# Kernel optimization log

Hardware: AMD Instinct MI355X
Metric: run time of the kernel (lower is better)

## Reference

```python
import math
import jax
import jax.numpy as jnp
from jax import lax
import numpy as np

D_MODEL = 1024
BATCH = 16
SEQ = 4096
DEPTH = 4

CTX_LEN = 256
GRID_W = 64
D_MIX = D_MODEL
GROUP_W = D_MIX // 4
H_A = 4
HKV_A = 2
G_A = H_A // HKV_A
DH_A = GROUP_W // H_A
WINDOW = 128
BLK = 128
HY_W = GROUP_W
HY_ORDER = 2
HY_SHORT = 3
HY_BANDS = 16
HY_EMB = 1 + 2 * HY_BANDS
HY_HID = 64
HY_TARGET = 1e-2
HY_FAST = 0.3
HY_SLOW = 1.5
H_C = 4
DH_C = GROUP_W // H_C
CHUNK_C = 64
H_D = 4
DH_D = GROUP_W // (2 * H_D)
N_EXPERTS = 16
EC_CAPACITY = 2
D_EXPERT = D_MODEL
ROPE_BASE = 10000.0
EPS = 1e-6
NEG = -1e30
IN_SPLITS = (H_A * DH_A, HKV_A * DH_A, HKV_A * DH_A,
             3 * HY_W,
             H_C * DH_C, H_C * DH_C, H_C * DH_C, H_C * DH_C,
             4 * H_C,
             2 * H_D * DH_D, 2 * H_D * DH_D, 2 * H_D * DH_D)
IN_WIDTH = sum(IN_SPLITS)


def _rms(x, g):
    xf = x.astype(jnp.float32)
    y = xf * lax.rsqrt(jnp.mean(xf * xf, axis=-1, keepdims=True) + EPS)
    return y.astype(x.dtype) * g.astype(x.dtype)


def _split_cols(p):
    return jnp.split(p, np.cumsum(IN_SPLITS)[:-1].tolist(), axis=-1)


def _axial_tables(T, dh):
    rows = T // GRID_W
    r = jnp.broadcast_to(jnp.arange(rows, dtype=jnp.float32)[:, None], (rows, GRID_W)).reshape(T)
    col = jnp.broadcast_to(jnp.arange(GRID_W, dtype=jnp.float32)[None, :], (rows, GRID_W)).reshape(T)
    nf = dh // 4
    inv = ROPE_BASE ** (-jnp.arange(nf, dtype=jnp.float32) / nf)
    ang = jnp.stack([r[:, None] * inv, col[:, None] * inv], axis=1)
    return jnp.cos(ang), jnp.sin(ang)


def _rope2d(x, cos, sin):
    nf = x.shape[-1] // 4
    xr = x.reshape(*x.shape[:-1], 2, 2, nf)
    bshape = (x.shape[1],) + (1,) * (x.ndim - 3) + (2, nf)
    c = cos.reshape(bshape).astype(x.dtype)
    s = sin.reshape(bshape).astype(x.dtype)
    a, b = xr[..., 0, :], xr[..., 1, :]
    return jnp.stack([a * c - b * s, b * c + a * s], axis=-2).reshape(x.shape)


def _sink_softmax(s, sink):
    m = jnp.maximum(jnp.max(s, axis=-1, keepdims=True), sink)
    p = jnp.exp(s - m)
    return p / (jnp.sum(p, axis=-1, keepdims=True) + jnp.exp(sink - m))


def _window_gqa(qc, kc, vc, ql, kl, vl, q_gain, k_gain, sink, cos, sin, ctx_out):
    B, T = ql.shape[:2]
    S = kc.shape[1]
    nb = T // BLK
    scale = DH_A ** -0.5
    sink_hg = sink.astype(jnp.float32).reshape(HKV_A, G_A, 1, 1)
    kc = _rms(kc.reshape(B, S, HKV_A, DH_A), k_gain)
    vc = vc.reshape(B, S, HKV_A, DH_A)
    ql = _rope2d(_rms(ql.reshape(B, T, H_A, DH_A), q_gain), cos, sin)
    kl = _rope2d(_rms(kl.reshape(B, T, HKV_A, DH_A), k_gain), cos, sin)
    qb = ql.reshape(B, nb, BLK, HKV_A, G_A, DH_A)

    def windows(t):
        tp = jnp.pad(t, ((0, 0), (BLK, BLK), (0, 0), (0, 0))).reshape(B, nb + 2, BLK, HKV_A, DH_A)
        return jnp.concatenate([tp[:, :-2], tp[:, 1:-1], tp[:, 2:]], axis=2)

    kw = windows(kl)
    vw = windows(vl.reshape(B, T, HKV_A, DH_A))
    kpos = jnp.arange(-BLK, T + BLK).reshape(nb + 2, BLK)
    kpos = jnp.concatenate([kpos[:-2], kpos[1:-1], kpos[2:]], axis=1)
    qpos = jnp.arange(T).reshape(nb, BLK)
    valid = ((jnp.abs(qpos[:, :, None] - kpos[:, None, :]) <= WINDOW)
             & (kpos >= 0)[:, None, :] & (kpos < T)[:, None, :])
    s_loc = jnp.einsum('bnqhgd,bnkhd->bnhgqk', qb, kw).astype(jnp.float32) * scale
    s_loc = jnp.where(valid[None, :, None, None], s_loc, NEG)
    s_ctx = jnp.einsum('bnqhgd,bkhd->bnhgqk', qb, kc).astype(jnp.float32) * scale
    p = _sink_softmax(jnp.concatenate([s_loc, s_ctx], axis=-1), sink_hg).astype(vl.dtype)
    nk = 3 * BLK
    ol = (jnp.einsum('bnhgqk,bnkhd->bnqhgd', p[..., :nk], vw)
          + jnp.einsum('bnhgqk,bkhd->bnqhgd', p[..., nk:], vc)).reshape(B, T, H_A * DH_A)
    oc = None
    if ctx_out:
        qcg = _rms(qc.reshape(B, S, H_A, DH_A), q_gain).reshape(B, S, HKV_A, G_A, DH_A)
        sc = jnp.einsum('bqhgd,bkhd->bhgqk', qcg, kc).astype(jnp.float32) * scale
        pc = _sink_softmax(sc, sink_hg).astype(vc.dtype)
        oc = jnp.einsum('bhgqk,bkhd->bqhgd', pc, vc).reshape(B, S, H_A * DH_A)
    return oc, ol


def _hyena_spectra(L, fw1, fb1, freq, fw2, fb2, fw3):
    f32 = jnp.float32
    t = jnp.linspace(0.0, 1.0, L, dtype=f32)[:, None]
    w = 2.0 * math.pi * jnp.arange(L, dtype=f32)[:, None] / L
    bands = jnp.linspace(1e-4, HY_BANDS - 1, HY_BANDS, dtype=f32)
    z = jnp.concatenate([t, jnp.cos(bands * w), -jnp.sin(bands * w)], axis=-1)
    fr = freq.astype(f32)
    h = jnp.sin(fr * (z @ fw1.astype(f32) + fb1.astype(f32)))
    h = jnp.sin(fr * (h @ fw2.astype(f32) + fb2.astype(f32)))
    h = (h @ fw3.astype(f32)).reshape(L, 2, HY_ORDER, HY_W)
    deltas = jnp.abs(jnp.linspace(math.log(HY_TARGET) / HY_SLOW, math.log(HY_TARGET) / HY_FAST, HY_W, dtype=f32))
    h = h * jnp.exp(-t * deltas)[:, None, None, :]
    two_sided = jnp.concatenate([h[:, 0], jnp.zeros((1, HY_ORDER, HY_W), f32), jnp.flip(h[1:, 1], axis=0)], axis=0)
    two_sided = two_sided * lax.rsqrt(jnp.sum(two_sided * two_sided, axis=0, keepdims=True) + EPS)
    return jnp.fft.rfft(two_sided, axis=0)


def _fftconv(z, spec, bias):
    L = z.shape[1]
    zf = z.astype(jnp.float32)
    y = jnp.fft.irfft(jnp.fft.rfft(zf, n=2 * L, axis=1) * spec, n=2 * L, axis=1)[:, :L]
    return (y + zf * bias.astype(jnp.float32)).astype(z.dtype)


def _hyena_mixer(uc, ul, conv_w, fw1, fb1, freq, fw2, fb2, fw3, bias, ctx_out):
    def run(u):
        L = u.shape[1]
        up = jnp.pad(u, ((0, 0), (1, 1), (0, 0)))
        u = conv_w[0] * up[:, 0:L] + conv_w[1] * up[:, 1:L + 1] + conv_w[2] * up[:, 2:L + 2]
        v, x1, x2 = jnp.split(u, 3, axis=-1)
        spec = _hyena_spectra(L, fw1, fb1, freq, fw2, fb2, fw3)
        z = v
        for n, gate in enumerate((x1, x2)):
            z = gate * _fftconv(z, spec[:, n], bias[n])
        return z
    return (run(uc) if ctx_out else None), run(ul)


def _mlstm_scan(q, k, v, ig, lf, state, emit):
    B, H, T, d = q.shape
    nc = T // CHUNK_C

    def chunks(t):
        return jnp.moveaxis(t.reshape(B, H, nc, CHUNK_C, *t.shape[3:]), 2, 0)

    tril = jnp.tril(jnp.ones((CHUNK_C, CHUNK_C), dtype=bool))

    def step(carry, xs):
        C, n, m = carry
        qc, kc, vc, ic, fc = xs
        b = jnp.cumsum(fc, axis=-1)
        g_end = b[..., -1:] - b + ic
        m_new = jnp.maximum(b[..., -1] + m, jnp.max(g_end, axis=-1))
        w_prev = jnp.exp(b[..., -1] + m - m_new)
        w_tok = jnp.exp(g_end - m_new[..., None])
        C_new = w_prev[..., None, None] * C + jnp.einsum('bhs,bhse,bhsk->bhek', w_tok, vc, kc)
        n_new = w_prev[..., None] * n + jnp.einsum('bhs,bhsk->bhk', w_tok, kc)
        if not emit:
            return (C_new, n_new, m_new), None
        logw = jnp.where(tril, b[..., :, None] - b[..., None, :] + ic[..., None, :], NEG)
        inter = b + m[..., None]
        m_t = jnp.maximum(inter, jnp.max(logw, axis=-1))
        w_in = jnp.exp(inter - m_t)
        s = jnp.einsum('bhtk,bhsk->bhts', qc, kc) * jnp.exp(logw - m_t[..., None])
        num = w_in[..., None] * jnp.einsum('bhek,bhtk->bhte', C, qc) + jnp.einsum('bhts,bhse->bhte', s, vc)
        den = w_in * jnp.einsum('bhk,bhtk->bht', n, qc) + jnp.sum(s, axis=-1)
        h = num / jnp.maximum(jnp.abs(den), jnp.exp(-m_t))[..., None]
        return (C_new, n_new, m_new), h

    carry, hs = lax.scan(step, state, tuple(chunks(t) for t in (q, k, v, ig, lf)))
    if not emit:
        return None, carry
    return jnp.moveaxis(hs, 0, 2).reshape(B, H, T, d), carry


def _mlstm_mixer(pc, pl, b_gate, norm_gain, ctx_out):
    f32 = jnp.float32

    def prep(q, k, v, g):
        B, L = q.shape[:2]

        def heads(t):
            return jnp.swapaxes(t.reshape(B, L, H_C, DH_C), 1, 2).astype(f32)

        gates = jnp.moveaxis(g.reshape(B, L, 4, H_C).astype(f32) + b_gate.astype(f32), 1, -1)
        return heads(q), heads(k) * DH_C ** -0.5, heads(v), gates

    qc, kc, vc, oc_pre, gc = pc
    ql, kl, vl, ol_pre, gl = pl
    Qc, Kc, Vc, Gc = prep(qc, kc, vc, gc)
    Ql, Kl, Vl, Gl = prep(ql, kl, vl, gl)
    B = ql.shape[0]
    s0 = (jnp.zeros((B, H_C, DH_C, DH_C), f32), jnp.zeros((B, H_C, DH_C), f32), jnp.zeros((B, H_C), f32))
    lsig = jax.nn.log_sigmoid

    def flip(t):
        return jnp.flip(t, axis=2)

    hcf, sf = _mlstm_scan(Qc, Kc, Vc, Gc[:, 0], lsig(Gc[:, 2]), s0, ctx_out)
    hlf, _ = _mlstm_scan(Ql, Kl, Vl, Gl[:, 0], lsig(Gl[:, 2]), sf, True)
    hcb, sb = _mlstm_scan(flip(Qc), flip(Kc), flip(Vc), flip(Gc[:, 1]), flip(lsig(Gc[:, 3])), s0, ctx_out)
    hlb, _ = _mlstm_scan(flip(Ql), flip(Kl), flip(Vl), flip(Gl[:, 1]), flip(lsig(Gl[:, 3])), sb, True)

    def out(h, o_pre):
        B_, L = o_pre.shape[:2]
        h = jnp.swapaxes(h, 1, 2)
        o = jax.nn.sigmoid(o_pre.reshape(B_, L, H_C, DH_C).astype(f32))
        return (o * _rms(h, norm_gain)).astype(o_pre.dtype).reshape(B_, L, H_C * DH_C)

    yl = out(hlf + flip(hlb), ol_pre)
    yc = out(hcf + flip(hcb), oc_pre) if ctx_out else None
    return yc, yl


def _diff_attn(qc, kc, vc, ql, kl, vl, q_gain, k_gain, lq1, lk1, lq2, lk2, sub_gain, lam_init, cos, sin, ctx_out):
    B, T = ql.shape[:2]
    S = kc.shape[1]
    nb = T // BLK
    scale = DH_D ** -0.5
    f32 = jnp.float32
    lam = (jnp.exp(jnp.sum(lq1.astype(f32) * lk1.astype(f32)))
           - jnp.exp(jnp.sum(lq2.astype(f32) * lk2.astype(f32))) + lam_init)
    kc = _rms(kc.reshape(B, S, H_D, 2, DH_D), k_gain)
    vc = vc.reshape(B, S, H_D, 2 * DH_D)
    ql = _rope2d(_rms(ql.reshape(B, T, H_D, 2, DH_D), q_gain), cos, sin)
    kl = _rope2d(_rms(kl.reshape(B, T, H_D, 2, DH_D), k_gain), cos, sin)
    k_all = jnp.concatenate([kl, kc], axis=1)
    v_all = jnp.concatenate([vl.reshape(B, T, H_D, 2 * DH_D), vc], axis=1)

    def attend(q, k, v):
        s = jnp.einsum('bqhcd,bkhcd->bhcqk', q, k).astype(f32) * scale
        p = jax.nn.softmax(s, axis=-1)
        a = (p[:, :, 0] - lam * p[:, :, 1]).astype(v.dtype)
        return jnp.einsum('bhqk,bkhe->bqhe', a, v)

    def post(o):
# ... rest of the reference not shown
```

## Files before the change

kernel.hip:

```cpp
#include <hip/hip_runtime.h>
#include <stdint.h>
#include <stdio.h>

typedef unsigned short bf16_t;
typedef short bf16x8 __attribute__((ext_vector_type(8)));
typedef short s16x4 __attribute__((ext_vector_type(4)));
typedef float f32x4 __attribute__((ext_vector_type(4)));
typedef float f32x16 __attribute__((ext_vector_type(16)));
typedef unsigned u32x4 __attribute__((ext_vector_type(4)));
typedef unsigned u32x2 __attribute__((ext_vector_type(2)));
#define LAS __attribute__((address_space(3)))

#define NB 16
#define TL 4096
#define TCX 256
#define DM 1024
#define NROWL 65536
#define NROWC 4096
#define NROW 69632
#define PW 2304
#define INW 3088
#define NEXP 16
#define CAPL 512
#define CAPC 32
// ... 879 lines not shown
                asm volatile("" ::: "memory"); }
            const float v1 = reduce16_transpose(part, lane);
            const int jx = ((lane >> 5) & 1) * 8 + ((lane >> 4) & 1) * 4 + ((lane >> 3) & 1) * 2 + ((lane >> 2) & 1);
            if ((lane & 3) == 0) GT[(size_t)row * 16 + jx] = v1;
        }
    }
    __syncthreads();
}
struct AttnItem { int qrow0, qpos0, qcol, kcol, vcol, ycol; int nt0, krow0, kpos0, masked; int nt1, krow1; float M2, sink2, lam, postscale; const float* subgain; };
#define FA_LD 72

template <int NC>
__device__ __forceinline__ void fattn_item(const bf16_t* __restrict__ P, bf16_t* __restrict__ Y, const AttnItem& it, unsigned char* smem) {
    constexpr int KS = (NC == 2) ? 2 : 4;
    const int tid = my_tid(), lane = tid & 63, w = tid >> 6, h = lane >> 5, lq = lane & 31;
    bf16_t* Kb = (bf16_t*)smem;
    bf16_t* Vb = Kb + 2 * 64 * FA_LD;
    const LAS unsigned char* vlds = (const LAS unsigned char*)(smem) + 2 * 64 * FA_LD * 2;
    bf16x8 qf[NC][KS];
    { const bf16_t* qp = P + (size_t)(it.qrow0 + 32 * w + lq) * PW + it.qcol + 8 * h;
#pragma unroll
      for (int c = 0; c < NC; ++c)
#pragma unroll
          for (int s = 0; s < KS; ++s) qf[c][s] = *(const bf16x8*)(qp + 32 * c + 16 * s); }
    f32x16 O[NC][2]; float lsum[NC];
#pragma unroll
    for (int c = 0; c < NC; ++c) { lsum[c] = 0.f;
#pragma unroll
        for (int dt = 0; dt < 2; ++dt)
#pragma unroll
            for (int r = 0; r < 16; ++r) O[c][dt][r] = 0.f; }
    const int ntot = it.nt0 + it.nt1;
    const int ldkey = tid >> 3, ldch = tid & 7;
    const int vlane = ((4 * h + ((lane & 15) >> 2)) * FA_LD + 16 * ((lane >> 4) & 1) + 4 * (lane & 3)) * 2;
    u32x4 kreg, vreg;
    { const int krow = it.nt0 > 0 ? it.krow0 : it.krow1; const bf16_t* kp = P + (size_t)(krow + ldkey) * PW;
      kreg = *(const u32x4*)(kp + it.kcol + ldch * 8); vreg = *(const u32x4*)(kp + it.vcol + ldch * 8); }
    __syncthreads();
    *(u32x4*)(Kb + ldkey * FA_LD + ldch * 8) = kreg; *(u32x4*)(Vb + ldkey * FA_LD + ldch * 8) = vreg;
    __syncthreads();
    const int qpos = it.qpos0 + 32 * w + lq;
    for (int kt = 0; kt < ntot; ++kt) {
        const int buf = kt & 1;
        int kpos = 0; bool msk = false;
        if (kt < it.nt0) { kpos = it.kpos0 + 64 * kt; msk = it.masked != 0; }
        if (kt + 1 < ntot) { const int k2 = kt + 1; const int krow = k2 < it.nt0 ? it.krow0 + 64 * k2 : it.krow1 + 64 * (k2 - it.nt0);
            const bf16_t* kp = P + (size_t)(krow + ldkey) * PW; kreg = *(const u32x4*)(kp + it.kcol + ldch * 8); vreg = *(const u32x4*)(kp + it.vcol + ldch * 8); }
        bool skip = false;
        if (msk) { const int q0 = it.qpos0 + 32 * w; skip = (kpos > q0 + 31 + 128) || (kpos + 63 < q0 - 128); }
        if (!skip) {
            const bf16_t* kb = Kb + buf * 64 * FA_LD; const LAS unsigned char* vb = vlds + buf * 64 * FA_LD * 2 + vlane;
#pragma unroll
            for (int sub = 0; sub < 2; ++sub) {
                unsigned pk[NC][2][4];
#pragma unroll
                for (int c = 0; c < NC; ++c) {
                    f32x16 S;
#pragma unroll
                    for (int r = 0; r < 16; ++r) S[r] = -it.M2;
#pragma unroll
                    for (int s = 0; s < KS; ++s) { const bf16x8 a = *(const bf16x8*)(kb + (32 * sub + lq) * FA_LD + 32 * c + 16 * s + 8 * h);
                        S = __builtin_amdgcn_mfma_f32_32x32x16_bf16(a, qf[c][s], S, 0, 0, 0); }
                    float pv[16];
#pragma unroll
                    for (int r = 0; r < 16; ++r) { pv[r] = fast_exp2(S[r]);
                        if (NC == 1) { if (msk) { const int d = qpos - (kpos + 32 * sub + CROW(r, lane)); if (d > 128 || d < -128) pv[r] = 0.f; } } }
#pragma unroll
                    for (int r = 0; r < 16; ++r) lsum[c] += pv[r];
#pragma unroll
                    for (int s = 0; s < 2; ++s)
#pragma unroll
                        for (int jj = 0; jj < 4; ++jj) pk[c][s][jj] = pg8::cvt_pk_bf16(pv[8 * s + 2 * jj], pv[8 * s + 2 * jj + 1]);
                }
#pragma unroll
                for (int s = 0; s < 2; ++s)
#pragma unroll
                    for (int dt = 0; dt < 2; ++dt) {
                        const s16x4 lo = tr_read(vb + (32 * sub + 16 * s) * FA_LD * 2 + 64 * dt), hi = tr_read(vb + (32 * sub + 16 * s + 8) * FA_LD * 2 + 64 * dt);
                        const bf16x8 a = __builtin_shufflevector(lo, hi, 0, 1, 2, 3, 4, 5, 6, 7);
#pragma unroll
                        for (int c = 0; c < NC; ++c) { u32x4 bw; bw.x = pk[c][s][0]; bw.y = pk[c][s][1]; bw.z = pk[c][s][2]; bw.w = pk[c][s][3];
                            O[c][dt] = __builtin_amdgcn_mfma_f32_32x32x16_bf16(a, __builtin_bit_cast(bf16x8, bw), O[c][dt], 0, 0, 0); }
                    }
            }
        }
        if (kt + 1 < ntot) { bf16_t* kd = Kb + (buf ^ 1) * 64 * FA_LD; bf16_t* vd = Vb + (buf ^ 1) * 64 * FA_LD;
            *(u32x4*)(kd + ldkey * FA_LD + ldch * 8) = kreg; *(u32x4*)(vd + ldkey * FA_LD + ldch * 8) = vreg; }
        __syncthreads();
    }
    float linv[NC];
#pragma unroll
    for (int c = 0; c < NC; ++c) { const float l = lsum[c] + __shfl_xor(lsum[c], 32); linv[c] = (NC == 1) ? 1.0f / (l + fast_exp2(it.sink2 - it.M2)) : 1.0f / l; }
    bf16_t* yp = Y + (size_t)(it.qrow0 + 32 * w + lq) * DM + it.ycol + 4 * h;
    if (NC == 1) {
#pragma unroll
        for (int dt = 0; dt < 2; ++dt)
#pragma unroll
            for (int g = 0; g < 4; ++g) { u32x2 wv; wv.x = pg8::cvt_pk_bf16(O[0][dt][4 * g] * linv[0], O[0][dt][4 * g + 1] * linv[0]); wv.y = pg8::cvt_pk_bf16(O[0][dt][4 * g + 2] * linv[0], O[0][dt][4 * g + 3] * linv[0]);
                *(u32x2*)(yp + 32 * dt + 8 * g) = wv; }
    } else {
        const float a1 = it.lam * linv[NC - 1];
        float ss = 0.f;
#pragma unroll
        for (int dt = 0; dt < 2; ++dt)
#pragma unroll
            for (int r = 0; r < 16; ++r) { const float v = O[0][dt][r] * linv[0] - a1 * O[NC - 1][dt][r]; O[0][dt][r] = v; ss += v * v; }
        ss += __shfl_xor(ss, 32);
        const float rinv = rsqrtf(ss * (1.0f / 64.0f) + EPSF) * it.postscale;
        const float* sg = it.subgain + 4 * h;
#pragma unroll
        for (int dt = 0; dt < 2; ++dt)
#pragma unroll
            for (int g = 0; g < 4; ++g) { const float4 gg = *(const float4*)(sg + 32 * dt + 8 * g);
                u32x2 wv; wv.x = pg8::cvt_pk_bf16(O[0][dt][4 * g] * rinv * gg.x, O[0][dt][4 * g + 1] * rinv * gg.y); wv.y = pg8::cvt_pk_bf16(O[0][dt][4 * g + 2] * rinv * gg.z, O[0][dt][4 * g + 3] * rinv * gg.w);
                *(u32x2*)(yp + 32 * dt + 8 * g) = wv; }
    }
}


#define FD_RING 4
__device__ __forceinline__ void fattn_d_item(const bf16_t* __restrict__ P, bf16_t* __restrict__ Y, const AttnItem& it, unsigned char* smem) {
    const int tid = my_tid(), lane = tid & 63, w = tid >> 6, h = lane >> 5, lq = lane & 31;
    bf16_t* ring = (bf16_t*)smem;
    const LAS unsigned char* rlds = (const LAS unsigned char*)smem;
    constexpr int TB = 64 * FA_LD * 2;
    bf16x8 qf[2][2];
    { const bf16_t* qp = P + (size_t)(it.qrow0 + 32 * w + lq) * PW + it.qcol + 8 * h;
#pragma unroll
      for (int c = 0; c < 2; ++c)
#pragma unroll
          for (int s = 0; s < 2; ++s) qf[c][s] = *(const bf16x8*)(qp + 32 * c + 16 * s); }
    f32x16 O[2][2]; float lsum[2] = {0.f, 0.f};
#pragma unroll
    for (int c = 0; c < 2; ++c)
#pragma unroll
        for (int dt = 0; dt < 2; ++dt)
#pragma unroll
            for (int r = 0; r < 16; ++r) O[c][dt][r] = 0.f;
    const int ntot = it.nt0 + it.nt1;
    const int ldkey = tid >> 3, ldch = tid & 7;
    const int vlane = ((4 * h + ((lane & 15) >> 2)) * FA_LD + 16 * ((lane >> 4) & 1) + 4 * (lane & 3)) * 2;
    const int klane = (lq * FA_LD + 8 * h) * 2;
#define FD_TROW(k) ((k) < it.nt0 ? it.krow0 + 64 * (k) : it.krow1 + 64 * ((k) - it.nt0))
#define FD_GLOAD(k) do { const bf16_t* kp_ = P + (size_t)(FD_TROW(k) + ldkey) * PW; kreg = *(const u32x4*)(kp_ + it.kcol + ldch * 8); vreg = *(const u32x4*)(kp_ + it.vcol + ldch * 8); } while (0)
#define FD_LSTORE(k) do { bf16_t* d_ = ring + (size_t)((k) & (FD_RING - 1)) * 2 * 64 * FA_LD + ldkey * FA_LD + ldch * 8; *(u32x4*)d_ = kreg; *(u32x4*)(d_ + 64 * FA_LD) = vreg; } while (0)
    u32x4 kreg, vreg;
    __syncthreads();
    FD_GLOAD(0); FD_LSTORE(0);
    if (ntot > 1) { FD_GLOAD(1); FD_LSTORE(1); }
    __syncthreads();
    f32x16 zero16;
#pragma unroll
    for (int r = 0; r < 16; ++r) zero16[r] = 0.f;
    f32x16 S;
    { const LAS unsigned char* kb = rlds + klane;
      S = __builtin_amdgcn_mfma_f32_32x32x16_bf16(*(const LAS bf16x8*)(kb), qf[0][0], zero16, 0, 0, 0);
      S = __builtin_amdgcn_mfma_f32_32x32x16_bf16(*(const LAS bf16x8*)(kb + 32), qf[0][1], S, 0, 0, 0); }
    unsigned pkp[2][4];
#pragma unroll
    for (int s = 0; s < 2; ++s)
#pragma unroll
        for (int j = 0; j < 4; ++j) pkp[s][j] = 0u;
    for (int kt = 0; kt < ntot; ++kt) {
        if (kt + 2 < ntot) FD_GLOAD(kt + 2);
        const LAS unsigned char* cb = rlds + (size_t)(kt & (FD_RING - 1)) * 2 * TB;
        const LAS unsigned char* nb = rlds + (size_t)((kt + 1) & (FD_RING - 1)) * 2 * TB;
        const LAS unsigned char* pb = rlds + (size_t)((kt + FD_RING - 1) & (FD_RING - 1)) * 2 * TB;
#pragma unroll
        for (int u = 0; u < 4; ++u) {
            const int c = u & 1;
            const int nsub = ((u + 1) & 3) >> 1, nc = (u + 1) & 1;
            const int psub = ((u + 3) & 3) >> 1, pc = (u + 3) & 1;
            const LAS unsigned char* ka = ((u < 3) ? cb : nb) + klane + (32 * nsub) * FA_LD * 2 + 64 * nc;
            const LAS unsigned char* va = ((u > 0) ? cb : pb) + TB + vlane + (32 * psub) * FA_LD * 2;
            const bf16x8 kf0 = *(const LAS bf16x8*)(ka), kf1 = *(const LAS bf16x8*)(ka + 32);
            bf16x8 vf[2][2];
#pragma unroll
            for (int s = 0; s < 2; ++s)
#pragma unroll
                for (int dt = 0; dt < 2; ++dt) { const s16x4 lo = tr_read(va + (16 * s) * FA_LD * 2 + 64 * dt), hi = tr_read(va + (16 * s + 8) * FA_LD * 2 + 64 * dt);
                    vf[s][dt] = __builtin_shufflevector(lo, hi, 0, 1, 2, 3, 4, 5, 6, 7); }
            __builtin_amdgcn_sched_barrier(0);
            unsigned pkc[2][4];
#pragma unroll
            for (int s = 0; s < 2; ++s) {
                float pv[8];
#pragma unroll
                for (int j = 0; j < 8; ++j) pv[j] = fast_exp2(S[8 * s + j]);
                lsum[c] += ((pv[0] + pv[1]) + (pv[2] + pv[3])) + ((pv[4] + pv[5]) + (pv[6] + pv[7]));
#pragma unroll
                for (int jj = 0; jj < 4; ++jj) pkc[s][jj] = pg8::cvt_pk_bf16(pv[2 * jj], pv[2 * jj + 1]);
            }
            __builtin_amdgcn_sched_barrier(0);
            if ((u < 3) || (kt + 1 < ntot)) {
                S = __builtin_amdgcn_mfma_f32_32x32x16_bf16(kf0, qf[nc][0], zero16, 0, 0, 0);
                S = __builtin_amdgcn_mfma_f32_32x32x16_bf16(kf1, qf[nc][1], S, 0, 0, 0); }
            if ((u > 0) || (kt > 0)) {
#pragma unroll
                for (int s = 0; s < 2; ++s) { u32x4 bw; bw.x = pkp[s][0]; bw.y = pkp[s][1]; bw.z = pkp[s][2]; bw.w = pkp[s][3];
#pragma unroll
                    for (int dt = 0; dt < 2; ++dt) O[pc][dt] = __builtin_amdgcn_mfma_f32_32x32x16_bf16(vf[s][dt], __builtin_bit_cast(bf16x8, bw), O[pc][dt], 0, 0, 0); } }
            __builtin_amdgcn_sched_barrier(0);
#pragma unroll
            for (int s = 0; s < 2; ++s)
#pragma unroll
                for (int j = 0; j < 4; ++j) pkp[s][j] = pkc[s][j];
        }
        if (kt + 2 < ntot) FD_LSTORE(kt + 2);
        __syncthreads();
    }
    { const LAS unsigned char* va = rlds + (size_t)((ntot - 1) & (FD_RING - 1)) * 2 * TB + TB + vlane + 32 * FA_LD * 2;
#pragma unroll
      for (int s = 0; s < 2; ++s) { u32x4 bw; bw.x = pkp[s][0]; bw.y = pkp[s][1]; bw.z = pkp[s][2]; bw.w = pkp[s][3];
#pragma unroll
          for (int dt = 0; dt < 2; ++dt) {
              const s16x4 lo = tr_read(va + (16 * s) * FA_LD * 2 + 64 * dt), hi = tr_read(va + (16 * s + 8) * FA_LD * 2 + 64 * dt);
              const bf16x8 a = __builtin_shufflevector(lo, hi, 0, 1, 2, 3, 4, 5, 6, 7);
              O[1][dt] = __builtin_amdgcn_mfma_f32_32x32x16_bf16(a, __builtin_bit_cast(bf16x8, bw), O[1][dt], 0, 0, 0); } } }
#undef FD_TROW
#undef FD_GLOAD
#undef FD_LSTORE
    float linv[2];
#pragma unroll
    for (int c = 0; c < 2; ++c) { const float l = lsum[c] + __shfl_xor(lsum[c], 32); linv[c] = 1.0f / l; }
    bf16_t* yp = Y + (size_t)(it.qrow0 + 32 * w + lq) * DM + it.ycol + 4 * h;
    const float a1 = it.lam * linv[1];
    float ss = 0.f;
#pragma unroll
    for (int dt = 0; dt < 2; ++dt)
#pragma unroll
        for (int r = 0; r < 16; ++r) { const float v = O[0][dt][r] * linv[0] - a1 * O[1][dt][r]; O[0][dt][r] = v; ss += v * v; }
    ss += __shfl_xor(ss, 32);
    const float rinv = rsqrtf(ss * (1.0f / 64.0f) + EPSF) * it.postscale;
    const float* sg = it.subgain + 4 * h;
#pragma unroll
    for (int dt = 0; dt < 2; ++dt)
#pragma unroll
        for (int g = 0; g < 4; ++g) { const float4 gg = *(const float4*)(sg + 32 * dt + 8 * g);
            u32x2 wv; wv.x = pg8::cvt_pk_bf16(O[0][dt][4 * g] * rinv * gg.x, O[0][dt][4 * g + 1] * rinv * gg.y); wv.y = pg8::cvt_pk_bf16(O[0][dt][4 * g + 2] * rinv * gg.z, O[0][dt][4 * g + 3] * rinv * gg.w);
            *(u32x2*)(yp + 32 * dt + 8 * g) = wv; }
}

__device__ __forceinline__ float max_abs_vec(const float* g, int n) { float m = 0.f; for (int i = 0; i < n; ++i) m = fmaxf(m, fabsf(g[i])); return m; }

__device__ __forceinline__ int attn_item_remap(int x0, int G) {
    if (G != 256 || x0 >= 1024) return x0;
    const int i = x0 >> 8, bid = x0 & 255, xcd = bid & 7, slot = bid >> 3;
    const int bh = i * 16 + xcd * 2 + (slot >> 4), n = slot & 15;
    return bh * 16 + n;
}
__device__ __forceinline__ void phase_attnA(const Params& p, int l, unsigned char* smem) {
    unsigned char* ws = launder_ws(p.ws);
    const bf16_t* P = (const bf16_t*)(ws + WS_P); bf16_t* Y = (bf16_t*)(ws + WS_U);
    const float bound = 8.0f * LOG2E * 1.02f * max_abs_vec(PIN(I_AQN) + l * 64, 64) * max_abs_vec(PIN(I_AKN) + l * 64, 64);
    const int nitems = (l == DEPTH - 1) ? 1024 : 1088;
    for (int x0 = blockIdx.x; x0 < nitems; x0 += gridDim.x) {
        const int x = attn_item_remap(x0, gridDim.x);
        AttnItem it; it.subgain = nullptr; it.lam = 0.f; it.postscale = 1.f;
        int b, h, n;
        if (x < 1024) { b = x >> 6; h = (x >> 4) & 3; n = x & 15;
            const int lo = max(0, 256 * n - 128), hi = min(TL, 256 * n + 384);
            it.qrow0 = b * TL + 256 * n; it.qpos0 = 256 * n; it.nt0 = (hi - lo) >> 6; it.krow0 = b * TL + lo; it.kpos0 = lo; it.masked = 1; }
        else { const int y = x - 1024; b = y >> 2; h = y & 3;
            it.qrow0 = NROWL + b * TCX; it.qpos0 = 0; it.nt0 = 0; it.krow0 = 0; it.kpos0 = 0; it.masked = 0; }
        it.nt1 = 4; it.krow1 = NROWL + b * TCX;
        it.qcol = h * 64; it.kcol = 256 + (h >> 1) * 64; it.vcol = 384 + (h >> 1) * 64; it.ycol = h * 64;
        it.sink2 = PIN(I_ASINK)[l * 4 + h] * LOG2E; it.M2 = fmaxf(bound, it.sink2);
        fattn_item<1>(P, Y, it, smem);
    }
}
__device__ __forceinline__ void phase_attnD(const Params& p, int l, unsigned char* smem) {
    unsigned char* ws = launder_ws(p.ws);
    const bf16_t* P = (const bf16_t*)(ws + WS_P); bf16_t* Y = (bf16_t*)(ws + WS_U);
    const float bound = 5.656854249f * LOG2E * 1.02f * max_abs_vec(PIN(I_DQN) + l * 32, 32) * max_abs_vec(PIN(I_DKN) + l * 32, 32);
    float d1 = 0.f, d2 = 0.f;
    for (int i = 0; i < 32; ++i) { d1 += PIN(I_LQ1)[l * 32 + i] * PIN(I_LK1)[l * 32 + i]; d2 += PIN(I_LQ2)[l * 32 + i] * PIN(I_LK2)[l * 32 + i]; }
    const float lam_init = 0.8f - 0.6f * expf(-0.3f * (float)l);
    const float lam = expf(d1) - expf(d2) + lam_init;
    const int nitems = (l == DEPTH - 1) ? 1024 : 1088;
    for (int x0 = blockIdx.x; x0 < nitems; x0 += gridDim.x) {
        const int x = attn_item_remap(x0, gridDim.x);
        AttnItem it; it.subgain = PIN(I_DSUB) + l * 64; it.lam = lam; it.postscale = 1.0f - lam_init; it.sink2 = 0.f; it.M2 = bound;
        int b, h, n;
        if (x < 1024) { b = x >> 6; h = (x >> 4) & 3; n = x & 15;
            it.qrow0 = b * TL + 256 * n; it.qpos0 = 0; it.nt0 = 64; it.krow0 = b * TL; it.kpos0 = 0; it.masked = 0; }
        else { const int y = x - 1024; b = y >> 2; h = y & 3;
            it.qrow0 = NROWL + b * TCX; it.qpos0 = 0; it.nt0 = 0; it.krow0 = 0; it.kpos0 = 0; it.masked = 0; }
        it.nt1 = 4; it.krow1 = NROWL + b * TCX;
        it.qcol = 1536 + h * 64; it.kcol = 1792 + h * 64; it.vcol = 2048 + h * 64; it.ycol = 768 + h * 64;
        if (bound < 100.0f) fattn_d_item(P, Y, it, smem); else fattn_item<2>(P, Y, it, smem);
    }
}

#define HY_ZROWS 4160
#define HY_FLEN 8256
#define HY_OFF_F (HY_ZROWS * 32)
#define HY_OFF_MISC (HY_OFF_F + HY_FLEN * 2)

__device__ __forceinline__ void hy_kloop(const LAS unsigned char* zs, const LAS bf16_t* fs, int w, int lane, f32x4 (&acc)[4][8]) {
    const int i = lane & 15, q = lane >> 4, qq = (lane & 15) >> 2, pp = lane & 3;
    const LAS bf16_t* ap = fs + (4096 - 512 * w + 8 * q - 8 * i);
    const LAS unsigned char* bp = zs + (8 * q + qq) * 32 + pp * 8;
    bf16x8 an[4];
#pragma unroll
    for (int m = 0; m < 4; ++m) an[m] = *(const LAS bf16x8*)(ap - 128 * m);
#pragma unroll 1
    for (int ks = 0; ks < 129; ++ks) {
        bf16x8 a[4];
#pragma unroll
        for (int m = 0; m < 4; ++m) a[m] = an[m];
#pragma unroll
        for (int m = 0; m < 4; ++m) an[m] = *(const LAS bf16x8*)(ap + 32 * (ks + 1) - 128 * m);
#pragma unroll
        for (int r = 0; r < 8; ++r) {
            const s16x4 lo = tr_read(bp + (32 * ks + r) * 32), hi = tr_read(bp + (32 * ks + r) * 32 + 128);
            const bf16x8 b = __builtin_shufflevector(lo, hi, 0, 1, 2, 3, 4, 5, 6, 7);
#pragma unroll
            for (int m = 0; m < 4; ++m) acc[m][r] = __builtin_amdgcn_mfma_f32_16x16x32_bf16(a[m], b, acc[m][r], 0, 0, 0);
        }
    }
}
__device__ __forceinline__ float hy_sconv(const bf16_t* u, int t, int T, float c0, float c1, float c2) {
    const int tm = t > 0 ? t - 1 : 0, tp = t < T - 1 ? t + 1 : T - 1;
    const float um = bf2f(u[tm]), u0 = bf2f(u[t]), up = bf2f(u[tp]);
    return (t > 0 ? c0 : 0.f) * um + c1 * u0 + (t < T - 1 ? c2 : 0.f) * up;
}
__device__ __forceinline__ void hy_gate8(const bf16_t* ub  , int t0, float c0, float c1, float c2, float (&g)[8]) {
    const u32x4 raw = *(const u32x4*)ub; const float hl = bf2f(ub[-1]), hr = bf2f(ub[8]);
    float x[10];
    x[0] = t0 > 0 ? hl : 0.f; x[9] = t0 + 8 < 4096 ? hr : 0.f;
    x[1] = bflo(raw.x); x[2] = bfhi(raw.x); x[3] = bflo(raw.y); x[4] = bfhi(raw.y); x[5] = bflo(raw.z); x[6] = bfhi(raw.z); x[7] = bflo(raw.w); x[8] = bfhi(raw.w);
#pragma unroll
    for (int e = 0; e < 8; ++e) g[e] = c0 * x[e] + c1 * x[e + 1] + c2 * x[e + 2];
}
__device__ __forceinline__ float block_sum(float v, float* red  ) {
    v = wave_sum(v);
    __syncthreads();
    if ((my_tid() & 63) == 0) red[my_tid() >> 6] = v;
    __syncthreads();
    float s = 0.f;
#pragma unroll
    for (int w = 0; w < 8; ++w) s += red[w];
    return s;
}

__device__ __forceinline__ void phase_hyena(const Params& p, int l, unsigned char* smem) {
    unsigned char* ws = launder_ws(p.ws);
    LAS unsigned char* lds = (LAS unsigned char*)smem;
    bf16_t* Zs = (bf16_t*)smem; bf16_t* Fs = (bf16_t*)(smem + HY_OFF_F);
    float* fw3c = (float*)(smem + HY_OFF_MISC);
    float* red = fw3c + 256;
    float* HT = (float*)smem;
    const bf16_t* UT = (const bf16_t*)(ws + WS_UT);
    bf16_t* YT = (bf16_t*)(ws + WS_YT);
// ... 167 lines not shown
    const int tid = my_tid(), lane = tid & 63, w = tid >> 6;
    bf16_t* Kt = (bf16_t*)smem;
    bf16_t* VwF = Kt + 64 * 72;
    bf16_t* VwB = VwF + 64 * 72;
    float* Vs = (float*)(VwB + 64 * 72);
    float* vec = Vs + 64 * 65;
    float* igf = vec, *igb = vec + 64, *lff = vec + 128, *lfb = vec + 192, *wf = vec + 256, *wb = vec + 320, *scal = vec + 384;
    const bf16_t* P = (const bf16_t*)(ws + WS_P);
    const float* GT = (const float*)(ws + WS_GATES);
    bf16_t* MLA = (bf16_t*)(ws + WS_MLA); float* MLN = (float*)(ws + WS_MLN); float* MLS = (float*)(ws + WS_MLS);
    const float* bg = PIN(I_BGATE) + l * 16;
    for (int it = blockIdx.x; it < ML_ITEMS; it += gridDim.x) {
        int b, head, tc, tok0, jf, jb; ml_decode(it, b, head, tc, tok0, jf, jb);
        __syncthreads();
        { const int s = tid >> 3, ch = tid & 7;
          const bf16_t* pr = P + (size_t)(tok0 + s) * PW + head * 64 + ch * 8;
          const u32x4 kv = *(const u32x4*)(pr + 768), vv = *(const u32x4*)(pr + 1024);
          const unsigned kw[4] = {kv.x, kv.y, kv.z, kv.w}, vw[4] = {vv.x, vv.y, vv.z, vv.w};
#pragma unroll
          for (int i = 0; i < 4; ++i) { Kt[(ch * 8 + 2 * i) * 72 + s] = f2bf(bflo(kw[i]) * 0.125f); Kt[(ch * 8 + 2 * i + 1) * 72 + s] = f2bf(bfhi(kw[i]) * 0.125f);
              Vs[s * 65 + ch * 8 + 2 * i] = bflo(vw[i]); Vs[s * 65 + ch * 8 + 2 * i + 1] = bfhi(vw[i]); } }
        if (tid < 64) { const float* g = GT + (size_t)(tok0 + tid) * 16;
            igf[tid] = g[head] + bg[head]; igb[tid] = g[4 + head] + bg[4 + head]; lff[tid] = log_sigmoid(g[8 + head] + bg[8 + head]); lfb[tid] = log_sigmoid(g[12 + head] + bg[12 + head]); }
        __syncthreads();
        if (tid < 128) {
            const int dirw = tid >> 6, tau = tid & 63, s = dirw ? 63 - tau : tau;
            const float lf = dirw ? lfb[s] : lff[s], ig = dirw ? igb[s] : igf[s];
            float cum = lf;
#pragma unroll
            for (int o = 1; o < 64; o <<= 1) { const float n = __shfl_up(cum, o); if (tau >= o) cum += n; }
            const float B = __shfl(cum, 63);
            const float ge = B - cum + ig;
            const float ml = wave_max(ge);
            (dirw ? wb : wf)[s] = expf(ge - ml);
            if (tau == 0) { scal[2 * dirw] = B; scal[2 * dirw + 1] = ml; } }
        __syncthreads();
        { const int e = tid >> 3, sc = (tid & 7) * 8; u32x4 a, c2; float x[8], y[8];
#pragma unroll
          for (int i = 0; i < 8; ++i) { const float v = Vs[(sc + i) * 65 + e]; x[i] = v * wf[sc + i]; y[i] = v * wb[sc + i]; }
          a.x = pack_bf16(x[0], x[1]); a.y = pack_bf16(x[2], x[3]); a.z = pack_bf16(x[4], x[5]); a.w = pack_bf16(x[6], x[7]);
          c2.x = pack_bf16(y[0], y[1]); c2.y = pack_bf16(y[2], y[3]); c2.z = pack_bf16(y[4], y[5]); c2.w = pack_bf16(y[6], y[7]);
          *(u32x4*)(VwF + e * 72 + sc) = a; *(u32x4*)(VwB + e * 72 + sc) = c2; }
        __syncthreads();
        const int dir = w >> 2, wl = w & 3, te = wl >> 1, tk = wl & 1;
        const int seq = (b * 4 + head) * 2 + dir, j = dir ? jb : jf;
        bf16_t* dst = MLA + ((size_t)seq * 68 + j) * 4096;
        { f32x16 C;
#pragma unroll
          for (int r = 0; r < 16; ++r) C[r] = 0.f;
          C = mma32((dir ? VwB : VwF) + 32 * te * 72, 72, Kt + 32 * tk * 72, 72, 64, C, lane);
#pragma unroll
          for (int r = 0; r < 16; ++r) dst[(32 * te + CROW(r, lane)) * 64 + 32 * tk + (lane & 31)] = f2bf(C[r]); }
        if (wl == 0) {
            const float* wv = dir ? wb : wf; float s = 0.f;
            for (int t = 0; t < 64; ++t) s += wv[t] * bf2f(Kt[lane * 72 + t]);
            MLN[((size_t)seq * 68 + j) * 64 + lane] = s;
            if (lane == 0) { MLS[((size_t)seq * 68 + j) * 4 + 0] = scal[2 * dir]; MLS[((size_t)seq * 68 + j) * 4 + 1] = scal[2 * dir + 1]; }
        }
    }
    __syncthreads();
}

__device__ __forceinline__ void phase_ml_scan(const Params& p) {
    unsigned char* ws = launder_ws(p.ws);
    const int tid = my_tid();
    unsigned* MLA = (unsigned*)(ws + WS_MLA); float* MLN = (float*)(ws + WS_MLN); float* MLS = (float*)(ws + WS_MLS);
    for (int it = blockIdx.x; it < 512; it += gridDim.x) {
        const int seq = it >> 2, part = it & 3;
        unsigned* base = MLA + (size_t)seq * 68 * 2048 + part * 512 + tid;
        float* nb = MLN + (size_t)seq * 68 * 64 + part * 16 + tid;
        float* sc = MLS + (size_t)seq * 68 * 4;
        const bool hasn = tid < 16;
        float m = 0.f, c0 = 0.f, c1 = 0.f, cn = 0.f;
#define ML_SCAN_BATCH(NBATCH, J0) do { unsigned a[NBATCH]; float an[NBATCH], B[NBATCH], ML[NBATCH]; \
            _Pragma("unroll") for (int u = 0; u < NBATCH; ++u) { a[u] = base[(size_t)((J0) + u) * 2048]; an[u] = hasn ? nb[((J0) + u) * 64] : 0.f; B[u] = sc[((J0) + u) * 4]; ML[u] = sc[((J0) + u) * 4 + 1]; } \
            _Pragma("unroll") for (int u = 0; u < NBATCH; ++u) { \
                const float mn = fmaxf(B[u] + m, ML[u]); const float wp = expf(B[u] + m - mn), wa = expf(ML[u] - mn); \
                if (part == 0 && tid == 0) sc[((J0) + u) * 4 + 2] = m; \
                base[(size_t)((J0) + u) * 2048] = pack_bf16(c0, c1); if (hasn) nb[((J0) + u) * 64] = cn; \
                c0 = wp * c0 + wa * bflo(a[u]); c1 = wp * c1 + wa * bfhi(a[u]); cn = wp * cn + wa * an[u]; m = mn; } } while (0)
        for (int j0 = 0; j0 < 64; j0 += 8) ML_SCAN_BATCH(8, j0);
        ML_SCAN_BATCH(4, 64);
#undef ML_SCAN_BATCH
    }
}

__device__ __forceinline__ void phase_ml_out(const Params& p, int l, unsigned char* smem) {
    unsigned char* ws = launder_ws(p.ws);
    const int tid = my_tid(), lane = tid & 63, w = tid >> 6;
    const int DSZ = 71680;
    const bf16_t* P = (const bf16_t*)(ws + WS_P);
    const float* GT = (const float*)(ws + WS_GATES);
    const bf16_t* MLA = (const bf16_t*)(ws + WS_MLA); const float* MLN = (const float*)(ws + WS_MLN); const float* MLS = (const float*)(ws + WS_MLS);
    bf16_t* Y = (bf16_t*)(ws + WS_U);
    const float* bg = PIN(I_BGATE) + l * 16; const float* mln = PIN(I_MLNORM) + l * 64;
    for (int it = blockIdx.x; it < ML_ITEMS; it += gridDim.x) {
        int b, head, tc, tok0, jf, jb; ml_decode(it, b, head, tc, tok0, jf, jb);
        if (l == DEPTH - 1 && tc < 4) continue;
        __syncthreads();
        {   const int s = tid >> 3, ch = tid & 7;
            const bf16_t* pr = P + (size_t)(tok0 + s) * PW + head * 64 + ch * 8;
            const u32x4 qv = *(const u32x4*)(pr + 512), kv = *(const u32x4*)(pr + 768), vv = *(const u32x4*)(pr + 1024);
            u32x4 ks; ks.x = pack_bf16(bflo(kv.x) * 0.125f, bfhi(kv.x) * 0.125f); ks.y = pack_bf16(bflo(kv.y) * 0.125f, bfhi(kv.y) * 0.125f);
            ks.z = pack_bf16(bflo(kv.z) * 0.125f, bfhi(kv.z) * 0.125f); ks.w = pack_bf16(bflo(kv.w) * 0.125f, bfhi(kv.w) * 0.125f);
            const unsigned vw[4] = {vv.x, vv.y, vv.z, vv.w};
#pragma unroll
            for (int d = 0; d < 2; ++d) { unsigned char* D = smem + d * DSZ; const int tau = d ? 63 - s : s;
                bf16_t* Qd = (bf16_t*)D; bf16_t* Kd = Qd + 64 * 72; bf16_t* Bd = Kd + 64 * 72 + 64 * 136;
                *(u32x4*)(Qd + tau * 72 + ch * 8) = qv; *(u32x4*)(Kd + tau * 72 + ch * 8) = ks;
#pragma unroll
                for (int i = 0; i < 4; ++i) { Bd[(ch * 8 + 2 * i) * 136 + tau] = (bf16_t)(vw[i] & 0xffff); Bd[(ch * 8 + 2 * i + 1) * 136 + tau] = (bf16_t)(vw[i] >> 16); } }
#pragma unroll
            for (int d = 0; d < 2; ++d) { unsigned char* D = smem + d * DSZ; bf16_t* Bd = (bf16_t*)D + 2 * 64 * 72 + 64 * 136;
                const int seq = (b * 4 + head) * 2 + d, j = d ? jb : jf;
                const bf16_t* st = MLA + ((size_t)seq * 68 + j) * 4096;
                const int e = tid >> 3, k0 = (tid & 7) * 8;
                *(u32x4*)(Bd + e * 136 + 64 + k0) = *(const u32x4*)(st + e * 64 + k0); }
            if (tid < 128) { const int d = tid >> 6, tau = tid & 63, tk = d ? 63 - tau : tau;
                float* vecs = (float*)(smem + d * DSZ + 53248);
                const int seq = (b * 4 + head) * 2 + d, j = d ? jb : jf;
                vecs[3 * 64 + tau] = MLN[((size_t)seq * 68 + j) * 64 + tau];
                const float* g = GT + (size_t)(tok0 + tk) * 16;
                vecs[4 * 64 + tau] = g[4 * d + head] + bg[4 * d + head];
                vecs[5 * 64 + tau] = log_sigmoid(g[8 + 4 * d + head] + bg[8 + 4 * d + head]); }
        }
        __syncthreads();
        if (tid < 128) { const int d = tid >> 6, tau = tid & 63; float* vecs = (float*)(smem + d * DSZ + 53248);
            const int seq = (b * 4 + head) * 2 + d, j = d ? jb : jf;
            const float m = MLS[((size_t)seq * 68 + j) * 4 + 2];
            float cum = vecs[5 * 64 + tau];
#pragma unroll
            for (int o = 1; o < 64; o <<= 1) { const float n = __shfl_up(cum, o); if (tau >= o) cum += n; }
            float mm = vecs[4 * 64 + tau] - cum;
#pragma unroll
            for (int o = 1; o < 64; o <<= 1) { const float n = __shfl_up(mm, o); if (tau >= o) mm = fmaxf(mm, n); }
            const float mt = cum + fmaxf(m, mm);
            vecs[tau] = cum; vecs[64 + tau] = mt; vecs[128 + tau] = expf(cum + m - mt); }
        __syncthreads();
        const int d = w >> 2, wl = w & 3, tt = wl >> 1, tx = wl & 1;
        unsigned char* D = smem + d * DSZ;
        bf16_t* Qd = (bf16_t*)D; bf16_t* Kd = Qd + 64 * 72; bf16_t* Ad = Kd + 64 * 72; bf16_t* Bd = Ad + 64 * 136;
        float* vecs = (float*)(D + 53248); float* Hd = vecs + 7 * 64;
        {   f32x16 S;
#pragma unroll
            for (int r = 0; r < 16; ++r) S[r] = 0.f;
            S = mma32(Qd + 32 * tt * 72, 72, Kd + 32 * tx * 72, 72, 64, S, lane);
            const int s = 32 * tx + (lane & 31); const float bs = vecs[s], igs = vecs[4 * 64 + s];
#pragma unroll
            for (int r = 0; r < 16; ++r) { const int t = 32 * tt + CROW(r, lane);
                const float val = (s <= t) ? S[r] * expf(vecs[t] - bs + igs - vecs[64 + t]) : 0.f;
                Ad[t * 136 + s] = f2bf(val); }
            const int tl = tid & 255, t = tl >> 2, qd = tl & 3; const float wi = vecs[128 + t];
#pragma unroll
            for (int i = 0; i < 16; ++i) Ad[t * 136 + 64 + 16 * qd + i] = f2bf(bf2f(Qd[t * 72 + 16 * qd + i]) * wi);
        }
        __syncthreads();
        {   f32x16 N;
#pragma unroll
            for (int r = 0; r < 16; ++r) N[r] = 0.f;
            N = mma32(Ad + 32 * tt * 136, 136, Bd + 32 * tx * 136, 136, 128, N, lane);
#pragma unroll
            for (int r = 0; r < 16; ++r) Hd[(32 * tt + CROW(r, lane)) * 65 + 32 * tx + (lane & 31)] = N[r];
            const int tl = tid & 255;
            if (tl < 64) { float dn = 0.f; for (int s = 0; s < 64; ++s) dn += bf2f(Ad[tl * 136 + s]) + bf2f(Ad[tl * 136 + 64 + s]) * vecs[3 * 64 + s]; vecs[6 * 64 + tl] = dn; }
        }
        __syncthreads();
        {   const int s = tid >> 3, e0 = (tid & 7) * 8;
            const float* vF = (const float*)(smem + 53248); const float* HF = vF + 7 * 64;
            const float* vB = (const float*)(smem + DSZ + 53248); const float* HB = vB + 7 * 64;
            const int tb = 63 - s;
            const float rf = 1.0f / fmaxf(fabsf(vF[6 * 64 + s]), expf(-vF[64 + s])), rb = 1.0f / fmaxf(fabsf(vB[6 * 64 + tb]), expf(-vB[64 + tb]));
            float y[8], ss = 0.f;
#pragma unroll
            for (int i = 0; i < 8; ++i) { y[i] = HF[s * 65 + e0 + i] * rf + HB[tb * 65 + e0 + i] * rb; ss += y[i] * y[i]; }
            ss += __shfl_xor(ss, 1); ss += __shfl_xor(ss, 2); ss += __shfl_xor(ss, 4);
            const float rinv = rsqrtf(ss * (1.0f / 64.0f) + EPSF);
            const u32x4 ov = *(const u32x4*)(P + (size_t)(tok0 + s) * PW + 1280 + head * 64 + e0);
            const float op[8] = {bflo(ov.x), bfhi(ov.x), bflo(ov.y), bfhi(ov.y), bflo(ov.z), bfhi(ov.z), bflo(ov.w), bfhi(ov.w)};
            float o[8];
#pragma unroll
            for (int i = 0; i < 8; ++i) o[i] = y[i] * rinv * mln[e0 + i] / (1.0f + expf(-op[i]));
            u32x4 wv; wv.x = pack_bf16(o[0], o[1]); wv.y = pack_bf16(o[2], o[3]); wv.z = pack_bf16(o[4], o[5]); wv.w = pack_bf16(o[6], o[7]);
            *(u32x4*)(Y + (size_t)(tok0 + s) * DM + 512 + head * 64 + e0) = wv;
        }
    }
    __syncthreads();
}
#ifndef DUPMASK
#define DUPMASK 0
#endif
#define XBAR() do { XcdBarrier _b; _b.bar = (unsigned*)(launder_ws(p.ws) + WS_BAR); _b.x = xb_xcc_id(); _b.st = xbw; xcd_barrier(_b); if ((DUPMASK >> 13) & 1) xcd_barrier(_b); } while (0)
#define REP(k) for (int _rep = 0; _rep < 1 + ((DUPMASK >> (k)) & 1); ++_rep)
extern __shared__ __attribute__((aligned(16))) unsigned char smem_raw[];

__global__ void __launch_bounds__(NTHR, 2) trunk_fwd(Params p) {
    unsigned char* smem = smem_raw;
    volatile LAS unsigned* xbw = (volatile LAS unsigned*)(smem_raw + LDS_BYTES - 16);
    if (threadIdx.x == 0) { xbw[0] = 0u; xbw[1] = 0u; xbw[2] = 0u; xbw[3] = 0u; }
    __syncthreads();
    (void)xcd_barrier_post((unsigned*)(p.ws + WS_BAR), xbw);
    unsigned char* ws = p.ws;
    LAS unsigned char* lds = (LAS unsigned char*)smem_raw;
    const int G = gridDim.x, c = blockIdx.x;
    phase_W<0>(p, 0, smem);
    XBAR();
    phase_norm<1>(p, 0, smem);
    XBAR();
    for (int l = 0; l < DEPTH; ++l) {
        const bool last = (l == DEPTH - 1);
        REP(10) {   pg8::Gemm g; g.A = (const bf16_t*)(ws + WS_U); g.Bt = (const bf16_t*)(ws + WS_U); g.M = 0; g.N = 0; g.K = DM;
            InProjOrder S{G, c}; EpiInProj E{(bf16_t*)(ws + WS_P), (bf16_t*)(ws + WS_UT), PIN(I_DQN) + l * 32, PIN(I_DKN) + l * 32, (const float2*)(ws + WS_ROPE) + 64 * 16};
            pg8::gemm_phase(lds, g, S, E); }
        XBAR();
        phase_prep(p, l, smem);
        XBAR();
        REP(0) phase_hyena(p, l, smem);
        REP(1) phase_attnD(p, l, smem);
        REP(2) phase_attnA(p, l, smem);
        REP(3) phase_ml_local(p, l, smem);
        XBAR();
        phase_ml_scan(p);
        REP(9) phase_hy_transpose(p, l, smem);
        XBAR();
        REP(4) phase_ml_out(p, l, smem);
        XBAR();
        {   pg8::Gemm g; g.A = (const bf16_t*)(ws + WS_U); g.Bt = (const bf16_t*)(ws + WS_WOUT); g.M = 0; g.N = 0; g.K = DM;
            OutProjOrder S{G, c, last ? 256 : 272};
            EpiOut E{PIN(I_X), PIN(I_CTX), (bf16_t*)(ws + WS_XB), (const float*)(ws + WS_MOD + (size_t)(l & 1) * MOD_BYTES), l == 0 ? 1 : 0};
            pg8::gemm_phase(lds, g, S, E); }
        XBAR();
        REP(6) phase_norm<2>(p, l, smem);
        XBAR();
        REP(7) phase_topk(p, l, smem);
        XBAR();
        REP(11) {   pg8::Gemm g; g.A = (const bf16_t*)(ws + WS_U); g.Bt = (const bf16_t*)(ws + WS_WGU); g.M = 0; g.N = 0; g.K = DM;
            GateUpOrder S{G, c, last ? 32 : 34}; EpiGU E{(bf16_t*)(ws + WS_HID)};
            pg8::gemm_phase_gather(lds, g, S, E, (const int*)(ws + WS_SROW)); }
        XBAR();
        REP(12) {   pg8::Gemm g; g.A = (const bf16_t*)(ws + WS_HID); g.Bt = (const bf16_t*)(ws + WS_WD); g.M = 0; g.N = 0; g.K = DM;
            DownOrder S{G, c, last ? 32 : 34}; EpiDown E{(bf16_t*)(ws + WS_XE), (const float*)(ws + WS_SGATE)};
            pg8::gemm_phase(lds, g, S, E); }
        REP(5) if (l + 1 < DEPTH) phase_W<2>(p, l + 1, smem);
        XBAR();
        if (l + 1 < DEPTH) { REP(14) phase_combine<true>(p, l, smem); REP(5) phase_W<1>(p, l + 1, smem); XBAR(); }
        else phase_combine<false>(p, l, smem);
    }
}

extern "C" void kernel_launch(void* const* d_in, const int* in_sizes, int n_in, void* d_out, int out_size, void* d_ws, size_t ws_size, hipStream_t stream) {
    static int grid = 0;
    if (grid == 0) {
        if (n_in != 34 || out_size != NROWL * DM || ws_size < WS_END) { fprintf(stderr, "kernel_launch: unexpected shapes (n_in %d out %d ws %zu need %zu)\n", n_in, out_size, ws_size, (size_t)WS_END); grid = -1; return; }
        int dev = 0, cus = 0;
        if (hipGetDevice(&dev) != hipSuccess || hipDeviceGetAttribute(&cus, hipDeviceAttributeMultiprocessorCount, dev) != hipSuccess) { grid = -1; return; }
        if (hipFuncSetAttribute((const void*)trunk_fwd, hipFuncAttributeMaxDynamicSharedMemorySize, LDS_BYTES) != hipSuccess) { fprintf(stderr, "kernel_launch: hipFuncSetAttribute failed\n"); grid = -1; return; }
        int per_cu = 0;
        if (hipOccupancyMaxActiveBlocksPerMultiprocessor(&per_cu, (const void*)trunk_fwd, NTHR, LDS_BYTES) != hipSuccess || per_cu < 1) { fprintf(stderr, "kernel_launch: occupancy query says %d\n", per_cu); }
        (void)hipGetLastError();
        grid = cus;
        if (grid > 256) grid = 256;
        grid &= ~7;
    }
    if (grid <= 0) return;
    (void)hipMemsetAsync((char*)d_ws + WS_BAR, 0, 16384, stream);
    Params p{};
    for (int i = 0; i < 34; ++i) p.in[i] = (const float*)d_in[i];
    p.out = (float*)d_out; p.ws = (unsigned char*)d_ws;
    hipLaunchKernelGGL(trunk_fwd, dim3(grid), dim3(NTHR), LDS_BYTES, stream, p);
}
```

Baseline: 13.44 ms.

## Double-buffer attention scores to interleave exp with MFMA; vectorize mLSTM LDS loops

In the flash-attention inner loop, the score accumulator is split into two alternating buffers. A scheduling barrier is removed and sched_group_barrier hints are added so the next tile's QK MFMAs can interleave with the current tile's exp and pack VALU work. In the mLSTM kernel, the Q-scaling loop now uses 128-bit LDS loads and stores. The normalizer reduction, previously run serially by 64 threads, is spread across 256 threads with a DPP cross-lane reduce. The extra score buffer raises register pressure in the attention loop.

New measurement: 13.39 ms. Within noise of the previous version (-0.4%).

```diff
diff --git a/kernel.hip b/kernel.hip
--- a/kernel.hip
+++ b/kernel.hip
@@ -1055,10 +1055,10 @@
     f32x16 zero16;
 #pragma unroll
     for (int r = 0; r < 16; ++r) zero16[r] = 0.f;
-    f32x16 S;
+    f32x16 SS[2];
     { const LAS unsigned char* kb = rlds + klane;
-      S = __builtin_amdgcn_mfma_f32_32x32x16_bf16(*(const LAS bf16x8*)(kb), qf[0][0], zero16, 0, 0, 0);
-      S = __builtin_amdgcn_mfma_f32_32x32x16_bf16(*(const LAS bf16x8*)(kb + 32), qf[0][1], S, 0, 0, 0); }
+      SS[0] = __builtin_amdgcn_mfma_f32_32x32x16_bf16(*(const LAS bf16x8*)(kb), qf[0][0], zero16, 0, 0, 0);
+      SS[0] = __builtin_amdgcn_mfma_f32_32x32x16_bf16(*(const LAS bf16x8*)(kb + 32), qf[0][1], SS[0], 0, 0, 0); }
     unsigned pkp[2][4];
 #pragma unroll
     for (int s = 0; s < 2; ++s)
@@ -1084,25 +1084,28 @@
                 for (int dt = 0; dt < 2; ++dt) { const s16x4 lo = tr_read(va + (16 * s) * FA_LD * 2 + 64 * dt), hi = tr_read(va + (16 * s + 8) * FA_LD * 2 + 64 * dt);
                     vf[s][dt] = __builtin_shufflevector(lo, hi, 0, 1, 2, 3, 4, 5, 6, 7); }
             __builtin_amdgcn_sched_barrier(0);
+            f32x16& Sc = SS[u & 1]; f32x16& Sn = SS[(u + 1) & 1];
             unsigned pkc[2][4];
 #pragma unroll
             for (int s = 0; s < 2; ++s) {
                 float pv[8];
 #pragma unroll
-                for (int j = 0; j < 8; ++j) pv[j] = fast_exp2(S[8 * s + j]);
+                for (int j = 0; j < 8; ++j) pv[j] = fast_exp2(Sc[8 * s + j]);
                 lsum[c] += ((pv[0] + pv[1]) + (pv[2] + pv[3])) + ((pv[4] + pv[5]) + (pv[6] + pv[7]));
 #pragma unroll
                 for (int jj = 0; jj < 4; ++jj) pkc[s][jj] = pg8::cvt_pk_bf16(pv[2 * jj], pv[2 * jj + 1]);
             }
-            __builtin_amdgcn_sched_barrier(0);
             if ((u < 3) || (kt + 1 < ntot)) {
-                S = __builtin_amdgcn_mfma_f32_32x32x16_bf16(kf0, qf[nc][0], zero16, 0, 0, 0);
-                S = __builtin_amdgcn_mfma_f32_32x32x16_bf16(kf1, qf[nc][1], S, 0, 0, 0); }
+                Sn = __builtin_amdgcn_mfma_f32_32x32x16_bf16(kf0, qf[nc][0], zero16, 0, 0, 0);
+                Sn = __builtin_amdgcn_mfma_f32_32x32x16_bf16(kf1, qf[nc][1], Sn, 0, 0, 0); }
             if ((u > 0) || (kt > 0)) {
 #pragma unroll
                 for (int s = 0; s < 2; ++s) { u32x4 bw; bw.x = pkp[s][0]; bw.y = pkp[s][1]; bw.z = pkp[s][2]; bw.w = pkp[s][3];
 #pragma unroll
                     for (int dt = 0; dt < 2; ++dt) O[pc][dt] = __builtin_amdgcn_mfma_f32_32x32x16_bf16(vf[s][dt], __builtin_bit_cast(bf16x8, bw), O[pc][dt], 0, 0, 0); } }
+            __builtin_amdgcn_sched_group_barrier(0x2, 5, 0);
+#pragma unroll
+            for (int g = 0; g < 6; ++g) { __builtin_amdgcn_sched_group_barrier(0x8, 1, 0); __builtin_amdgcn_sched_group_barrier(0x2, 5, 0); }
             __builtin_amdgcn_sched_barrier(0);
 #pragma unroll
             for (int s = 0; s < 2; ++s)
@@ -1576,7 +1579,9 @@
                 Ad[t * 136 + s] = f2bf(val); }
             const int tl = tid & 255, t = tl >> 2, qd = tl & 3; const float wi = vecs[128 + t];
 #pragma unroll
-            for (int i = 0; i < 16; ++i) Ad[t * 136 + 64 + 16 * qd + i] = f2bf(bf2f(Qd[t * 72 + 16 * qd + i]) * wi);
+            for (int v = 0; v < 2; ++v) { const u32x4 q = *(const u32x4*)(Qd + t * 72 + 16 * qd + 8 * v); u32x4 o;
+                o.x = pack_bf16(bflo(q.x) * wi, bfhi(q.x) * wi); o.y = pack_bf16(bflo(q.y) * wi, bfhi(q.y) * wi); o.z = pack_bf16(bflo(q.z) * wi, bfhi(q.z) * wi); o.w = pack_bf16(bflo(q.w) * wi, bfhi(q.w) * wi);
+                *(u32x4*)(Ad + t * 136 + 64 + 16 * qd + 8 * v) = o; }
         }
         __syncthreads();
         {   f32x16 N;
@@ -1586,7 +1591,17 @@
 #pragma unroll
             for (int r = 0; r < 16; ++r) Hd[(32 * tt + CROW(r, lane)) * 65 + 32 * tx + (lane & 31)] = N[r];
             const int tl = tid & 255;
-            if (tl < 64) { float dn = 0.f; for (int s = 0; s < 64; ++s) dn += bf2f(Ad[tl * 136 + s]) + bf2f(Ad[tl * 136 + 64 + s]) * vecs[3 * 64 + s]; vecs[6 * 64 + tl] = dn; }
+            {
+                const int t = tl >> 2, qd = tl & 3; float dn = 0.f;
+                const u32x4 sa = *(const u32x4*)(Ad + t * 136 + 16 * qd), sb = *(const u32x4*)(Ad + t * 136 + 16 * qd + 8);
+                const u32x4 qa = *(const u32x4*)(Ad + t * 136 + 64 + 16 * qd), qb = *(const u32x4*)(Ad + t * 136 + 64 + 16 * qd + 8);
+                const float* nv = vecs + 3 * 64 + 16 * qd;
+                dn += (bflo(sa.x) + bfhi(sa.x)) + (bflo(sa.y) + bfhi(sa.y)) + (bflo(sa.z) + bfhi(sa.z)) + (bflo(sa.w) + bfhi(sa.w));
+                dn += (bflo(sb.x) + bfhi(sb.x)) + (bflo(sb.y) + bfhi(sb.y)) + (bflo(sb.z) + bfhi(sb.z)) + (bflo(sb.w) + bfhi(sb.w));
+                dn += bflo(qa.x) * nv[0] + bfhi(qa.x) * nv[1] + bflo(qa.y) * nv[2] + bfhi(qa.y) * nv[3] + bflo(qa.z) * nv[4] + bfhi(qa.z) * nv[5] + bflo(qa.w) * nv[6] + bfhi(qa.w) * nv[7];
+                dn += bflo(qb.x) * nv[8] + bfhi(qb.x) * nv[9] + bflo(qb.y) * nv[10] + bfhi(qb.y) * nv[11] + bflo(qb.z) * nv[12] + bfhi(qb.z) * nv[13] + bflo(qb.w) * nv[14] + bfhi(qb.w) * nv[15];
+                dn += dpp_get<DPP_XOR1>(dn); dn += dpp_get<DPP_XOR2>(dn);
+                if (qd == 0) vecs[6 * 64 + t] = dn; }
         }
         __syncthreads();
         {   const int s = tid >> 3, e0 = (tid & 7) * 8;
```
